# Kernel optimization log

Hardware: AMD Instinct MI355X
Metric: run time of the kernel (lower is better)

Reference implementation:

```python
import functools
import math
import jax
import jax.numpy as jnp
from jax import lax

D_MODEL = 1024
BATCH = 2
SEQ = 8192
DEPTH = 2

GRID_W = 64
CTX_LEN = 256
ROPE_THETA = 10000.0
NORM_EPS = 1e-6
NEG_INF = -1e30
BLOCK = 128
WINDOW = 128

A_HEADS = 8
A_KV_HEADS = 2
A_HEAD_DIM = 64
B_HEADS = 4
B_QK_DIM = 64
B_V_DIM = 2 * B_QK_DIM
A_Q_W = A_HEADS * A_HEAD_DIM
A_KV_W = A_KV_HEADS * A_HEAD_DIM
B_QK_W = B_HEADS * 2 * B_QK_DIM
B_V_W = B_HEADS * B_V_DIM
AB_Q_W = A_Q_W + B_QK_W
AB_IN_W = AB_Q_W + 2 * A_KV_W + B_QK_W + B_V_W
AB_OUT_W = A_Q_W + B_V_W

C_HEADS = 16
C_Q_LORA = 384
C_KV_LORA = 256
C_NOPE = 64
C_ROPE = 32
C_V = 64
C_IN_W = C_Q_LORA + C_KV_LORA + C_ROPE
C_OUT_W = C_HEADS * C_V

FFN_HIDDEN = ((8 * D_MODEL + 3 * 256 - 1) // (3 * 256)) * 256

N_EVEN = (DEPTH + 1) // 2
N_ODD = DEPTH // 2

F32 = jnp.float32


def rmsnorm(x, g):
    xf = x.astype(F32)
    y = xf * lax.rsqrt(jnp.mean(xf * xf, axis=-1, keepdims=True) + NORM_EPS)
    return (y * g.astype(F32)).astype(x.dtype)


def modulate(xn, shift, scale):
    return xn * (1.0 + scale) + shift


def joint_softmax(*logits):
    m = functools.reduce(jnp.maximum, [s.max(axis=-1, keepdims=True) for s in logits])
    e = [jnp.exp(s - m) for s in logits]
    inv = 1.0 / functools.reduce(jnp.add, [t.sum(axis=-1, keepdims=True) for t in e])
    return [t * inv for t in e]


def axial_rope_tables(rows, rot_dim):
    row = jnp.repeat(jnp.arange(rows, dtype=F32), GRID_W)
    col = jnp.tile(jnp.arange(GRID_W, dtype=F32), rows)
    axis_dim = rot_dim // 2
    inv_freq = ROPE_THETA ** (-jnp.arange(0, axis_dim, 2, dtype=F32) / axis_dim)
    ang = jnp.concatenate([row[:, None] * inv_freq, col[:, None] * inv_freq], axis=-1)
    return jnp.cos(ang), jnp.sin(ang)


def apply_axial_rope(x, tab):
    cos, sin = tab
    quarter = x.shape[-1] // 4
    xr, xc = jnp.split(x.astype(F32), 2, axis=-1)

    def rot(u, cs, sn):
        u1, u2 = jnp.split(u, 2, axis=-1)
        return jnp.concatenate([u1 * cs - u2 * sn, u2 * cs + u1 * sn], axis=-1)

    out = jnp.concatenate([
        rot(xr, cos[:, None, :quarter], sin[:, None, :quarter]),
        rot(xc, cos[:, None, quarter:], sin[:, None, quarter:])], axis=-1)
    return out.astype(x.dtype)


def to_blocks(t):
    b, n = t.shape[:2]
    return jnp.moveaxis(t.reshape(b, n // BLOCK, BLOCK, *t.shape[2:]), 1, 0)


def from_blocks(t):
    t = jnp.moveaxis(t, 0, 1)
    return t.reshape(t.shape[0], -1, *t.shape[3:])


def swiglu(h, w13, w2):
    gate, up = jnp.split(h @ w13, 2, axis=-1)
    return (jax.nn.silu(gate) * up) @ w2


def lambda_init(layer_idx):
    return 0.8 - 0.6 * math.exp(-0.3 * layer_idx)


def window_gqa_latent(q, k, v, k_ctx, v_ctx, sink):
    bsz, n, _, dh = q.shape
    nb = n // BLOCK
    g = A_HEADS // A_KV_HEADS
    scale = dh ** -0.5
    qb = q.reshape(bsz, nb, BLOCK, A_KV_HEADS, g, dh)

    def band(t):
        tp = jnp.pad(t, ((0, 0), (BLOCK, BLOCK), (0, 0), (0, 0)))
        tp = tp.reshape(bsz, nb + 2, BLOCK, A_KV_HEADS, dh)
        return jnp.concatenate([tp[:, :-2], tp[:, 1:-1], tp[:, 2:]], axis=2)

    kb, vb = band(k), band(v)
    s_loc = jnp.einsum('bnqhgd,bnkhd->bhgnqk', qb, kb).astype(F32) * scale
    s_ctx = jnp.einsum('bnqhgd,bchd->bhgnqc', qb, k_ctx).astype(F32) * scale
    qi = jnp.arange(BLOCK)[:, None]
    kj = jnp.arange(3 * BLOCK)[None, :]
    key_pos = (jnp.arange(nb)[:, None, None] - 1) * BLOCK + kj[None]
    valid = (jnp.abs(kj - BLOCK - qi) <= WINDOW)[None] & (key_pos >= 0) & (key_pos < n)
    s_loc = jnp.where(valid, s_loc, NEG_INF)
    s_sink = sink.astype(F32).reshape(1, A_KV_HEADS, g, 1, 1, 1)
    p_loc, p_ctx, _ = joint_softmax(s_loc, s_ctx, s_sink)
    o = (jnp.einsum('bhgnqk,bnkhd->bnqhgd', p_loc.astype(v.dtype), vb)
         + jnp.einsum('bhgnqc,bchd->bnqhgd', p_ctx.astype(v.dtype), v_ctx))
    return o.reshape(bsz, n, A_HEADS * dh)


def gqa_ctx(q, k, v, sink):
    bsz, t, _, dh = q.shape
    g = A_HEADS // A_KV_HEADS
    qg = q.reshape(bsz, t, A_KV_HEADS, g, dh)
    s = jnp.einsum('bqhgd,bkhd->bhgqk', qg, k).astype(F32) * dh ** -0.5
    p, _ = joint_softmax(s, sink.astype(F32).reshape(1, A_KV_HEADS, g, 1, 1))
    o = jnp.einsum('bhgqk,bkhd->bqhgd', p.astype(v.dtype), v)
    return o.reshape(bsz, t, A_HEADS * dh)


def diff_attend(q, kv_parts, lam):
    scale = q.shape[-1] ** -0.5
    logits = [jnp.einsum('bqhmd,bkhmd->bmhqk', q, k).astype(F32) * scale for k, _ in kv_parts]
    probs = joint_softmax(*logits)
    outs = [jnp.einsum('bhqk,bkhd->bqhd', (p[:, 0] - lam * p[:, 1]).astype(v.dtype), v)
            for p, (_, v) in zip(probs, kv_parts)]
    return functools.reduce(jnp.add, outs)


def diff_out(o, subln_g, lam_init):
    b, t = o.shape[:2]
    return (rmsnorm(o, subln_g) * (1.0 - lam_init)).reshape(b, t, -1)


def ab_queries(p_q):
    b, t = p_q.shape[:2]
    qa = p_q[..., :A_Q_W].reshape(b, t, A_HEADS, A_HEAD_DIM)
    qb = p_q[..., A_Q_W:].reshape(b, t, B_HEADS, 2, B_QK_DIM)
    return qa, qb


def ab_keys_values(p_kv):
    b, t = p_kv.shape[:2]
    o1 = A_KV_W
    o2 = 2 * A_KV_W
    o3 = o2 + B_QK_W
    ka = p_kv[..., :o1].reshape(b, t, A_KV_HEADS, A_HEAD_DIM)
    va = p_kv[..., o1:o2].reshape(b, t, A_KV_HEADS, A_HEAD_DIM)
    kb = p_kv[..., o2:o3].reshape(b, t, B_HEADS, 2, B_QK_DIM)
    vb = p_kv[..., o3:].reshape(b, t, B_HEADS, B_V_DIM)
    return ka, va, kb, vb


def rope_diff(t, tab):
    b, n = t.shape[:2]
    return apply_axial_rope(t.reshape(b, n, B_HEADS * 2, B_QK_DIM), tab).reshape(t.shape)


def mixer_ab(hx, hc, w_in, w_out, sink, lam_vec, subln_g, lam_init, tab, ctx_queries):
    p = hx @ w_in
    qa, qb = ab_queries(p[..., :AB_Q_W])
    ka, va, kb, vb = ab_keys_values(p[..., AB_Q_W:])
    qa, ka = apply_axial_rope(qa, tab), apply_axial_rope(ka, tab)
    qb, kb = rope_diff(qb, tab), rope_diff(kb, tab)
    if ctx_queries:
        pc = hc @ w_in
        cqa, cqb = ab_queries(pc[..., :AB_Q_W])
        cka, cva, ckb, cvb = ab_keys_values(pc[..., AB_Q_W:])
    else:
        cka, cva, ckb, cvb = ab_keys_values(hc @ w_in[:, AB_Q_W:])
    lv = lam_vec.astype(F32)
    lam = jnp.exp(jnp.sum(lv[0] * lv[1])) - jnp.exp(jnp.sum(lv[2] * lv[3])) + lam_init

    oa = window_gqa_latent(qa, ka, va, cka, cva, sink)
    ob = from_blocks(lax.map(lambda qblk: diff_attend(qblk, [(kb, vb), (ckb, cvb)], lam),
                             to_blocks(qb)))
    yx = jnp.concatenate([oa, diff_out(ob, subln_g, lam_init)], axis=-1) @ w_out
    if not ctx_queries:
        return yx, None
    oca = gqa_ctx(cqa, cka, cva, sink)
    ocb = diff_out(diff_attend(cqb, [(ckb, cvb)], lam), subln_g, lam_init)
    yc = jnp.concatenate([oca, ocb], axis=-1) @ w_out
    return yx, yc


def mla_queries(p_q, q_norm_g, wq_b):
    b, t = p_q.shape[:2]
    q = (rmsnorm(p_q, q_norm_g) @ wq_b).reshape(b, t, C_HEADS, C_NOPE + C_ROPE)
    return q[..., :C_NOPE], q[..., C_NOPE:]


def mla_keys_values(p_kv, kv_norm_g, wkv_b):
    b, t = p_kv.shape[:2]
    kv_lat, k_rope = p_kv[..., :C_KV_LORA], p_kv[..., C_KV_LORA:]
    kv = (rmsnorm(kv_lat, kv_norm_g) @ wkv_b).reshape(b, t, C_HEADS, C_NOPE + C_V)
    return kv[..., :C_NOPE], k_rope, kv[..., C_NOPE:]


def mla_attend(q_nope, q_rope, kv_parts):
    scale = (C_NOPE + C_ROPE) ** -0.5
    logits = [(jnp.einsum('bqhd,bkhd->bhqk', q_nope, kn)
               + jnp.einsum('bqhr,bkr->bhqk', q_rope, kr)).astype(F32) * scale
              for kn, kr, _ in kv_parts]
    probs = joint_softmax(*logits)
    outs = [jnp.einsum('bhqk,bkhd->bqhd', p.astype(v.dtype), v) for p, (_, _, v) in zip(probs, kv_parts)]
    return functools.reduce(jnp.add, outs)


def mixer_mla(hx, hc, w_in, q_norm_g, kv_norm_g, wq_b, wkv_b, w_out, tab, ctx_queries):
    bsz, n, _ = hx.shape
    p = hx @ w_in
    qn, qr = mla_queries(p[..., :C_Q_LORA], q_norm_g, wq_b)
    kn, kr, v = mla_keys_values(p[..., C_Q_LORA:], kv_norm_g, wkv_b)
    qr = apply_axial_rope(qr, tab)
    kr = apply_axial_rope(kr[:, :, None, :], tab)[:, :, 0, :]
    if ctx_queries:
        pc = hc @ w_in
        cqn, cqr = mla_queries(pc[..., :C_Q_LORA], q_norm_g, wq_b)
        ckn, ckr, cv = mla_keys_values(pc[..., C_Q_LORA:], kv_norm_g, wkv_b)
    else:
        ckn, ckr, cv = mla_keys_values(hc @ w_in[:, C_Q_LORA:], kv_norm_g, wkv_b)
    o = from_blocks(lax.map(lambda qs: mla_attend(qs[0], qs[1], [(kn, kr, v), (ckn, ckr, cv)]),
                            (to_blocks(qn), to_blocks(qr))))
    yx = o.reshape(bsz, n, C_OUT_W) @ w_out
    if not ctx_queries:
        return yx, None
    oc = mla_attend(cqn, cqr, [(ckn, ckr, cv)])
    yc = oc.reshape(bsz, hc.shape[1], C_OUT_W) @ w_out
    return yx, yc


def setup_inputs(seed: int = 0) -> dict:
    key = jax.random.key(seed)
    ks = jax.random.split(key, 20)

    def nrm(k, shape, scale):
        return jax.random.normal(k, shape, F32) * scale

    d = D_MODEL
    return {
        'x': nrm(ks[0], (BATCH, SEQ, d), 1.0),
        'c': nrm(ks[1], (BATCH, d), 1.0),
        'ctx': nrm(ks[2], (BATCH, CTX_LEN, d), 1.0),
        'c_ctx': nrm(ks[3], (d,), 1.0),
        'ada_w': nrm(ks[4], (DEPTH, d, 6 * d), 0.5 * d ** -0.5),
        'ada_b': nrm(ks[5], (DEPTH, 6 * d), 0.01),
        'norm_g': 1.0 + nrm(ks[6], (DEPTH, 4, d), 0.05),
        'ffn_w13': nrm(ks[7], (DEPTH, d, 2 * FFN_HIDDEN), d ** -0.5),
        'ffn_w2': nrm(ks[8], (DEPTH, FFN_HIDDEN, d), FFN_HIDDEN ** -0.5),
        'ab_w_in': nrm(ks[9], (N_EVEN, d, AB_IN_W), d ** -0.5),
        'ab_w_out': nrm(ks[10], (N_EVEN, AB_OUT_W, d), AB_OUT_W ** -0.5),
        'ab_sink': nrm(ks[11], (N_EVEN, A_HEADS), 0.5),
        'diff_lambda': nrm(ks[12], (N_EVEN, 4, B_QK_DIM), 0.1),
        'diff_subln_g': 1.0 + nrm(ks[13], (N_EVEN, B_V_DIM), 0.05),
        'mla_w_in': nrm(ks[14], (N_ODD, d, C_IN_W), d ** -0.5),
        'mla_q_norm_g': 1.0 + nrm(ks[15], (N_ODD, C_Q_LORA), 0.05),
# ... rest of the reference not shown
```

## Files before the change

kernel.hip:

```cpp
#include <hip/hip_runtime.h>
#include <hip/hip_cooperative_groups.h>
#include <cstdio>
#include <cstdint>
namespace cg = cooperative_groups;
#ifndef MK_PER_PHASE
#define MK_PER_PHASE 0
#endif
namespace pg8 {
#define PG8_LAS __attribute__((address_space(3)))
typedef unsigned short bf16_t;
typedef short bf16x8 __attribute__((ext_vector_type(8)));
typedef float f32x4 __attribute__((ext_vector_type(4)));
typedef unsigned u32x4 __attribute__((ext_vector_type(4)));
constexpr int BM = 256, BK = 64, HALF = 128, HTB = HALF * BK * 2  , STAGE_BYTES = 8 * HTB, NXCD = 8, WGM = 8;

__host__ __device__ __forceinline__ int lds_byte(int r, int c) { const int st = (r >> 4) * 2 + (c >> 5), rr = r & 15, cc = c & 31, ob = rr * 64 + cc * 2; return st * 1024 + (ob ^ (((ob >> 9) & 1) << 5)); }
__host__ __device__ __forceinline__ void stage_rc(int b, int& R, int& C) { const int st = b / 1024, sb = b % 1024, swz = sb ^ (((sb >> 9) & 1) << 5); R = (st >> 1) * 16 + swz / 64; C = (st & 1) * 32 + (swz % 64) / 2; }
__host__ __device__ __forceinline__ int perm32(int rho) { const int n = rho >> 4, i = rho & 15; return 8 * (i >> 2) + 4 * n + (i & 3); }

struct Unit { int pm, pn; };
struct Gemm { const bf16_t* A; const bf16_t* Bt; int M, N, K, lda; };

struct StaticOrder {
    int nM, nN, nwg, G, c;
    __host__ __device__ void init(int M, int N, int G_, int c_) { nM = M / BM; nN = N / BM; nwg = nM * nN; G = G_; c = c_; }
    __host__ __device__ bool next(int i, Unit& u) const {
        const long L = (long)i * G + c; if (L >= nwg) return false;
        int wgid = (int)L; { const int q = nwg / NXCD, r = nwg % NXCD, xcd = wgid % NXCD, off = wgid / NXCD; wgid = (xcd < r ? xcd * (q + 1) : r * (q + 1) + (xcd - r) * q) + off; }
        const int nig = WGM * nN, gid = wgid / nig, fm = gid * WGM, gsz = (nM - fm) < WGM ? (nM - fm) : WGM;
        u.pm = fm + ((wgid % nig) % gsz); u.pn = (wgid % nig) / gsz; return true;
    }
    __device__ __forceinline__ void a_ready(const Unit&) const {}
    __device__ __forceinline__ void done(const Unit&) const {}
};


__device__ __forceinline__ unsigned cvt_pk_bf16(float lo, float hi) { unsigned r; asm volatile("v_cvt_pk_bf16_f32 %0, %1, %2" : "=v"(r) : "v"(lo), "v"(hi)); return r; }
typedef float f32x2 __attribute__((ext_vector_type(2)));

template <class Epi, class Sched, bool ALIGN_EPI = false, bool SP2 = false>
__device__ __forceinline__ void gemm_phase(PG8_LAS unsigned char* lds, const Gemm g, const Sched& S, const Epi& E) {
    int tid_ = threadIdx.x; asm volatile("" : "+v"(tid_));
    const int tid = tid_, wid = __builtin_amdgcn_readfirstlane(tid >> 6), lane = tid & 63, wr = wid >> 2, wc = wid & 3, fr = lane & 15, fq = lane >> 4;
    const int K = g.K, nt = K / BK;
    unsigned voffA[2], voffB[2];
#pragma unroll
    for (int i = 0; i < 2; ++i) { int R, C; stage_rc(tid * 16 + i * 8192, R, C); const int Rb = Epi::PERM ? ((R & ~31) + perm32(R & 31)) : R;
        voffA[i] = (unsigned)(R * g.lda + C) * 2u; voffB[i] = (unsigned)(Rb * K + C) * 2u; }
    const size_t kstep = (size_t)(BK * 2);
    const size_t hstep = (size_t)HALF * K * 2;
    const size_t tstep = 2 * hstep; const size_t hstepA = (size_t)HALF * g.lda * 2, tstepA = 2 * hstepA;
    const unsigned ldsw = (unsigned)wid * 1024u;
    const int aoff = lds_byte(wr * 64 + fr, fq * 8), boff = lds_byte(wc * 32 + fr, fq * 8);
#define PG8_SA(b, h) (((b) * 2 + (h)) * HTB)
#define PG8_SB(b, h) ((4 + (b) * 2 + (h)) * HTB)
#define PG8_STAGE(bufoff, gbase, voff) do { _Pragma("unroll") for (int _i = 0; _i < 2; ++_i) \
        __builtin_amdgcn_global_load_lds((const unsigned*)((const char*)(gbase) + (voff)[_i]), (PG8_LAS unsigned*)(lds + (bufoff) + ldsw + _i * 8192), 16, 0, 0); } while (0)
#define PG8_LDA(dst, b, h) do { _Pragma("unroll") for (int m = 0; m < 4; ++m) _Pragma("unroll") for (int k = 0; k < 2; ++k) dst[m][k] = *(const PG8_LAS bf16x8*)(lds + PG8_SA(b, h) + aoff + m * 2048 + k * 1024); } while (0)
#define PG8_LDB(dst, b, h) do { _Pragma("unroll") for (int n = 0; n < 2; ++n) _Pragma("unroll") for (int k = 0; k < 2; ++k) dst[n][k] = *(const PG8_LAS bf16x8*)(lds + PG8_SB(b, h) + boff + n * 2048 + k * 1024); } while (0)
#define PG8_MMA(ai, bj, At, Bt) do { __builtin_amdgcn_s_setprio(1); _Pragma("unroll") for (int m = 0; m < 4; ++m) _Pragma("unroll") for (int n = 0; n < 2; ++n) _Pragma("unroll") for (int k = 0; k < 2; ++k) \
        acc[ai][bj][m][n] = __builtin_amdgcn_mfma_f32_16x16x32_bf16(Bt[n][k], At[m][k], acc[ai][bj][m][n], 0, 0, 0); __builtin_amdgcn_s_setprio(0); } while (0)
#define PG8_WAIT_V(n) asm volatile("s_waitcnt vmcnt(" #n ")" ::: "memory")
#define PG8_WAIT_L(n) asm volatile("s_waitcnt lgkmcnt(" #n ")" ::: "memory")
#define PG8_BAR __builtin_amdgcn_s_barrier()
#define PG8_SCHED __builtin_amdgcn_sched_barrier(0)
    Unit cur, nxt; int ui = 0;
    if (!S.next(0, cur)) return;
    f32x4 acc[2][2][4][2];
#pragma unroll
    for (int a = 0; a < 2; ++a)
#pragma unroll
        for (int b = 0; b < 2; ++b)
#pragma unroll
            for (int m = 0; m < 4; ++m)
#pragma unroll
                for (int n = 0; n < 2; ++n) acc[a][b][m][n] = (f32x4){0.f, 0.f, 0.f, 0.f};
    bf16x8 At[4][2], B0[2][2], B1[2][2];
    const char* cA = (const char*)g.A + (size_t)cur.pm * tstepA; const char* cB = (const char*)g.Bt + (size_t)cur.pn * tstep;
    S.a_ready(cur);
    if constexpr (SP2) {
        PG8_STAGE(PG8_SB(0, 0), cB, voffB); PG8_STAGE(PG8_SB(0, 1), cB + hstep, voffB); PG8_STAGE(PG8_SA(0, 0), cA, voffA); PG8_STAGE(PG8_SA(0, 1), cA + hstepA, voffA);
        if (wr == 1) PG8_BAR;
        PG8_WAIT_V(2); PG8_BAR;
        PG8_STAGE(PG8_SB(1, 0), cB + kstep, voffB); PG8_STAGE(PG8_SA(1, 0), cA + kstep, voffA); PG8_STAGE(PG8_SB(1, 1), cB + hstep + kstep, voffB);
        PG8_WAIT_V(6); PG8_BAR;
    } else {
        PG8_STAGE(PG8_SB(0, 0), cB, voffB); PG8_STAGE(PG8_SA(0, 0), cA, voffA); PG8_STAGE(PG8_SB(0, 1), cB + hstep, voffB); PG8_STAGE(PG8_SA(0, 1), cA + hstepA, voffA);
        if (wr == 1) PG8_BAR;
        PG8_WAIT_V(4); PG8_BAR;
        PG8_STAGE(PG8_SB(1, 0), cB + kstep, voffB); PG8_STAGE(PG8_SA(1, 0), cA + kstep, voffA); PG8_STAGE(PG8_SB(1, 1), cB + hstep + kstep, voffB);
        PG8_WAIT_V(6); PG8_BAR;
    }
    for (;;) {
        const bool has_next = S.next(ui + 1, nxt);
        const char* nA = has_next ? (const char*)g.A + (size_t)nxt.pm * tstepA : cA; const char* nB = has_next ? (const char*)g.Bt + (size_t)nxt.pn * tstep : cB;
        for (int t = 0; t < nt; t += 2) {
            const bool last = (t == nt - 2);
            const char* a1 = cA + (size_t)(t + 1) * kstep;
            const char* a2 = last ? nA : cA + (size_t)(t + 2) * kstep; const char* b2 = last ? nB : cB + (size_t)(t + 2) * kstep;
            const char* a3 = a2 + kstep; const char* b3 = b2 + kstep;
            if (last && has_next) S.a_ready(nxt);
            if constexpr (SP2) {
            PG8_LDB(B0, 0, 0); PG8_LDB(B1, 0, 1); PG8_SCHED; PG8_LDA(At, 0, 0); PG8_STAGE(PG8_SA(1, 1), a1 + hstepA, voffA);
            PG8_WAIT_V(8); PG8_WAIT_L(0); PG8_BAR; PG8_MMA(0, 0, At, B0); PG8_MMA(0, 1, At, B1); PG8_BAR; PG8_SCHED;
            PG8_LDA(At, 0, 1); PG8_STAGE(PG8_SB(0, 0), b2, voffB); PG8_STAGE(PG8_SB(0, 1), b2 + hstep, voffB); PG8_STAGE(PG8_SA(0, 0), a2, voffA);
            PG8_WAIT_V(8); PG8_WAIT_L(0); PG8_BAR; PG8_MMA(1, 0, At, B0); PG8_MMA(1, 1, At, B1); PG8_BAR; PG8_SCHED;
            PG8_LDB(B0, 1, 0); PG8_LDB(B1, 1, 1); PG8_SCHED; PG8_LDA(At, 1, 0); PG8_STAGE(PG8_SA(0, 1), a2 + hstepA, voffA);
            PG8_WAIT_V(8); PG8_WAIT_L(0); PG8_BAR; PG8_MMA(0, 0, At, B0); PG8_MMA(0, 1, At, B1); PG8_BAR; PG8_SCHED;
            PG8_LDA(At, 1, 1); PG8_STAGE(PG8_SB(1, 0), b3, voffB); PG8_STAGE(PG8_SB(1, 1), b3 + hstep, voffB); PG8_STAGE(PG8_SA(1, 0), a3, voffA);
            PG8_WAIT_V(8); PG8_WAIT_L(0); PG8_BAR; PG8_MMA(1, 0, At, B0); PG8_MMA(1, 1, At, B1); PG8_BAR; PG8_SCHED;
// ... 22 lines not shown
#pragma unroll
        for (int a = 0; a < 2; ++a)
#pragma unroll
            for (int b = 0; b < 2; ++b)
#pragma unroll
                for (int m = 0; m < 4; ++m)
#pragma unroll
                    for (int n = 0; n < 2; ++n) acc[a][b][m][n] = (f32x4){0.f, 0.f, 0.f, 0.f};
        cur = nxt; cA = nA; cB = nB; ++ui;
        if constexpr (ALIGN_EPI) { if (wr == 1) PG8_BAR; }
    }
    PG8_WAIT_V(0);
    if constexpr (!ALIGN_EPI) { if (wr == 0) PG8_BAR; }
    PG8_BAR;
    if constexpr (Epi::AFTER_DRAIN) { E.fused(acc, cur, wr, wc, fr, fq, lds, wid, lane); S.done(cur); }
#undef PG8_SA
#undef PG8_SB
#undef PG8_STAGE
#undef PG8_LDA
#undef PG8_LDB
#undef PG8_MMA
#undef PG8_WAIT_V
#undef PG8_WAIT_L
#undef PG8_BAR
#undef PG8_SCHED
}
}

#define DI __device__ __forceinline__
typedef pg8::bf16_t bf16_t;
// ... 20 lines not shown
constexpr size_t OFF_W = 5 * MiB;
constexpr size_t W_ABIN = OFF_W;
constexpr size_t W_ABOUT = W_ABIN + (size_t)2304 * 1024 * 2;
constexpr size_t W_13 = W_ABOUT + (size_t)1024 * 1024 * 2;
constexpr size_t W_2 = W_13 + (size_t)2 * 5632 * 1024 * 2;
constexpr size_t W_MIN = W_2 + (size_t)2 * 1024 * 2816 * 2;
constexpr size_t W_QB = W_MIN + (size_t)768 * 1024 * 2;
constexpr size_t W_KVB = W_QB + (size_t)1536 * 384 * 2;
constexpr size_t W_MOUT = W_KVB + (size_t)2048 * 256 * 2;
constexpr size_t W_END = W_MOUT + (size_t)1024 * 1024 * 2;
constexpr size_t OFF_HXR = 52 * MiB;
constexpr size_t OFF_YR = 85 * MiB;
constexpr size_t OFF_BIG = 151 * MiB;
constexpr size_t WS_END = OFF_BIG + (size_t)RT * FH * 2;
static_assert(W_END <= OFF_HXR && WS_END <= 256 * MiB, "ws map");
constexpr size_t OFF_QL = OFF_HXR, OFF_KVL = OFF_HXR + (size_t)RT * 384 * 2;

#define XB_TMO      128
#define XB_XCNT(j)  (256  + 64 * (j))
#define XB_XSUB(j)  (1280 + 64 * (j))
#define XB_XGEN(j)  (2304 + 64 * (j))
#define XB_TOP      3328
#define XB_TOPGEN   3392
#define XCD_BAR_WORDS 3456
#define XB_SPIN_CAP (1u << 18)

__device__ __forceinline__ unsigned xb_ld(unsigned* p)              { return __hip_atomic_load(p, __ATOMIC_RELAXED, __HIP_MEMORY_SCOPE_AGENT); }
__device__ __forceinline__ unsigned xb_add(unsigned* p, unsigned v) { return __hip_atomic_fetch_add(p, v, __ATOMIC_RELAXED, __HIP_MEMORY_SCOPE_AGENT); }
__device__ __forceinline__ unsigned xb_xcc_id() { return (unsigned)__builtin_amdgcn_s_getreg((3 << 11) | 20) & 0xFu; }
#define XB_SPIN(cond, bar) do { unsigned _sp = 0; while (cond) { __builtin_amdgcn_s_sleep(1); \
// ... 161 lines not shown
                        const f32x4 o0 = v0 * cs - v1 * sn, o1 = v1 * cs + v0 * sn; v0 = o0; v1 = o1;
                    }
                    v0 = v0 * sc; v1 = v1 * sc;
                    bf16_t* p = O + (size_t)row * 1536 + cb + wc * 32 + 4 * fq;
                    u32x2 w0, w1; w0.x = pg8::cvt_pk_bf16(v0[0], v0[1]); w0.y = pg8::cvt_pk_bf16(v0[2], v0[3]); w1.x = pg8::cvt_pk_bf16(v1[0], v1[1]); w1.y = pg8::cvt_pk_bf16(v1[2], v1[3]);
                    *(u32x2*)p = w0; *(u32x2*)(p + 16) = w1;
                }
        }
    }
};

template <class Epi>
DI void run_gemm(LAS unsigned char* lds, const bf16_t* A, int lda, const bf16_t* Bt, int M, int N, int K, const Epi& E) {
    int bx_ = blockIdx.x; asm volatile("" : "+s"(bx_));
    asm volatile("" : "+s"(M), "+s"(N), "+s"(K), "+s"(lda));
    pg8::Gemm g{A, Bt, M, N, K, lda}; pg8::StaticOrder S; S.init(M, N, (int)gridDim.x, bx_);
    pg8::gemm_phase<Epi, pg8::StaticOrder, true, true>(lds, g, S, E);
}

namespace att {
using bf16x8 = __attribute__((ext_vector_type(8))) short;
using s16x4 = __attribute__((ext_vector_type(4))) short;
using f32x16 = __attribute__((ext_vector_type(16))) float;
#define SBAR() __builtin_amdgcn_sched_barrier(0)
#define LBAR() asm volatile("s_waitcnt lgkmcnt(0)\n\ts_barrier" ::: "memory")
constexpr float THR = 11.5f, NEGBIG = -1e30f;
DI int crow(int r, int hi) { return (r & 3) + 8 * (r >> 2) + 4 * hi; }
DI unsigned cvtpk(float lo, float hi) { unsigned r; asm volatile("v_cvt_pk_bf16_f32 %0, %1, %2" : "=v"(r) : "v"(lo), "v"(hi)); return r; }
DI int kswz64(int row, int colB) { return row * 128 + (colB ^ (((row >> 1) & 7) << 4)); }
DI int kswz32(int row, int chunk) { return row * 64 + ((chunk ^ ((row >> 2) & 3)) << 4); }

DI void partialSM(f32x16& p0, f32x16& p1, float& m_reg, float& mn, float& alpha) {
// ... 10 lines not shown
    for (int r = 0; r < 16; ++r) { p0[r] = p0[r] - mn; p1[r] = p1[r] - mn; }
#pragma unroll
    for (int r = 0; r < 16; ++r) p0[r] = __builtin_amdgcn_exp2f(p0[r]);
}
DI void finishSM(f32x16& p0, f32x16& p1, float alpha, float& l_reg, bf16x8& pa0, bf16x8& pa1, bf16x8& pa2, bf16x8& pa3) {
#pragma unroll
    for (int r = 0; r < 16; ++r) p1[r] = __builtin_amdgcn_exp2f(p1[r]);
    float ps = 0;
#pragma unroll
    for (int r = 0; r < 16; ++r) ps += p0[r];
#pragma unroll
    for (int r = 0; r < 16; ++r) ps += p1[r];
    { auto rr = __builtin_amdgcn_permlane32_swap(__float_as_uint(ps), __float_as_uint(ps), false, false);
      ps = __uint_as_float(rr[0]) + __uint_as_float(rr[1]); }
    l_reg = l_reg * alpha + ps;
#define PK4(P, BASE, OUT) do { unsigned a0 = cvtpk(P[BASE + 0], P[BASE + 1]), a1 = cvtpk(P[BASE + 2], P[BASE + 3]);   \
    unsigned b0 = cvtpk(P[BASE + 4], P[BASE + 5]), b1 = cvtpk(P[BASE + 6], P[BASE + 7]);                              \
    auto r0 = __builtin_amdgcn_permlane32_swap(a0, b0, false, false); auto r1 = __builtin_amdgcn_permlane32_swap(a1, b1, false, false); \
    u32x4 w = {r0[0], r1[0], r0[1], r1[1]}; OUT = __builtin_bit_cast(bf16x8, w); } while (0)
    PK4(p0, 0, pa0); PK4(p0, 8, pa1); PK4(p1, 0, pa2); PK4(p1, 8, pa3);
#undef PK4
}
template <int DK2>
DI void qkt(f32x16& p0, f32x16& p1, const char* K1b, const char* K2b, const bf16x8* qr, int r32, int hi) {
    p0 = f32x16{}; p1 = f32x16{};
#pragma unroll
    for (int d0 = 0; d0 < 4; ++d0) { const int cb = d0 * 32 + hi * 16;
        const bf16x8 b0 = *reinterpret_cast<const bf16x8*>(K1b + kswz64(r32, cb));
        const bf16x8 b1 = *reinterpret_cast<const bf16x8*>(K1b + kswz64(32 + r32, cb));
        p0 = __builtin_amdgcn_mfma_f32_32x32x16_bf16(b0, qr[d0], p0, 0, 0, 0);
        p1 = __builtin_amdgcn_mfma_f32_32x32x16_bf16(b1, qr[d0], p1, 0, 0, 0); }
    if constexpr (DK2 > 0) {
#pragma unroll
        for (int d0 = 0; d0 < 2; ++d0) { const int ch = d0 * 2 + hi;
            const bf16x8 b0 = *reinterpret_cast<const bf16x8*>(K2b + kswz32(r32, ch));
            const bf16x8 b1 = *reinterpret_cast<const bf16x8*>(K2b + kswz32(32 + r32, ch));
            p0 = __builtin_amdgcn_mfma_f32_32x32x16_bf16(b0, qr[4 + d0], p0, 0, 0, 0);
            p1 = __builtin_amdgcn_mfma_f32_32x32x16_bf16(b1, qr[4 + d0], p1, 0, 0, 0); }
    }
}
DI void wmask(f32x16& p0, f32x16& p1, int kp, int qp, int hi) {
#pragma unroll
    for (int r = 0; r < 16; ++r) { const int d0 = kp + crow(r, hi) - qp, d1 = d0 + 32;
        if (d0 > 128 || d0 < -128) p0[r] = NEGBIG;
        if (d1 > 128 || d1 < -128) p1[r] = NEGBIG; }
}
template <int NC> DI int v_st(int k, int c) { const int kk = (k & ~0xC) | ((k & 4) << 1) | ((k & 8) >> 1); return ((kk >> 3) * NC + (c >> 5)) * 512 + ((kk & 7) * 32 + (c & 31)) * 2; }
DI int v_rd_base(int lane) { return ((lane & 3) << 3) | (((lane >> 2) & 3) << 6) | (((lane >> 4) & 1) << 5) | (((lane >> 5) & 1) << 8); }
template <int OFF> DI s16x4 tr_read(int vb) { s16x4 r; asm volatile("ds_read_b64_tr_b16 %0, %1 offset:%2" : "=&v"(r) : "v"(vb), "i"(OFF) : "memory"); return r; }
template <int NC, int D0> DI void pv_one(f32x16& od, int vb, bf16x8 pa0, bf16x8 pa1, bf16x8 pa2, bf16x8 pa3) {
    constexpr int KS = 2 * NC * 512, HF = NC * 512, B0 = D0 * 512;
    const s16x4 l0 = tr_read<B0 + 0 * KS>(vb), h0 = tr_read<B0 + 0 * KS + HF>(vb), l1 = tr_read<B0 + 1 * KS>(vb), h1 = tr_read<B0 + 1 * KS + HF>(vb);
    const s16x4 l2 = tr_read<B0 + 2 * KS>(vb), h2 = tr_read<B0 + 2 * KS + HF>(vb), l3 = tr_read<B0 + 3 * KS>(vb), h3 = tr_read<B0 + 3 * KS + HF>(vb);
    asm volatile("s_waitcnt lgkmcnt(0)" ::: "memory"); SBAR();
#define PKV(L, H) (bf16x8){L[0], L[1], L[2], L[3], H[0], H[1], H[2], H[3]}
    od = __builtin_amdgcn_mfma_f32_32x32x16_bf16(pa0, PKV(l0, h0), od, 0, 0, 0);
    od = __builtin_amdgcn_mfma_f32_32x32x16_bf16(pa1, PKV(l1, h1), od, 0, 0, 0);
    od = __builtin_amdgcn_mfma_f32_32x32x16_bf16(pa2, PKV(l2, h2), od, 0, 0, 0);
    od = __builtin_amdgcn_mfma_f32_32x32x16_bf16(pa3, PKV(l3, h3), od, 0, 0, 0);
#undef PKV
}
template <int NC> DI void pv_all(f32x16* o, int vb, bf16x8 pa0, bf16x8 pa1, bf16x8 pa2, bf16x8 pa3) {
    pv_one<NC, 0>(o[0], vb, pa0, pa1, pa2, pa3); pv_one<NC, 1>(o[1], vb, pa0, pa1, pa2, pa3);
    if constexpr (NC == 4) { pv_one<NC, 2>(o[2], vb, pa0, pa1, pa2, pa3); pv_one<NC, 3>(o[3], vb, pa0, pa1, pa2, pa3); }
}

struct Job {
    const bf16_t* Q; int ldq;
    const bf16_t* K1; int ldk1;
    const bf16_t* K2; int ldk2;
    const bf16_t* V; int ldv;
    int row1, nt1, row2, nt2;
    int win, qpos0, kpos0;
    float m0, l0;
    int omode;
    bf16_t* Ob; int ldo;
    float* Of; int ldf;
    float lam; const float* subg;
};
// ... 103 lines not shown
}

DI float wave_sum(float v) {
#pragma unroll
    for (int o = 1; o < 64; o <<= 1) v += __shfl_xor(v, o);
    return v;
}
DI unsigned pk2(float lo, float hi) { return pg8::cvt_pk_bf16(lo, hi); }

struct RowOp {
    const float* rin_lat; const float* rin_ctx;
    const float* Y; const float* gY; const float* gate;
    float* rout_lat; float* rout_ctx;
    const float* gN; const float* shift; const float* scale; bf16_t* H;
    int nrows;
};
DI void rowop_phase(const RowOp& P, int gw, int ngw, int lane) {
    for (int row = gw; row < P.nrows; row += ngw) {
        const int g = row < SEQ ? 0 : (row < RL ? 1 : 2);
        const float* xin = row < RL ? P.rin_lat + (size_t)row * DM : P.rin_ctx + (size_t)(row - RL) * DM;
        f32x4 x[4];
#pragma unroll
        for (int j = 0; j < 4; ++j) x[j] = *(const f32x4*)(xin + 4 * lane + 256 * j);
        if (P.Y) {
            f32x4 y[4]; float ss = 0.f;
#pragma unroll
            for (int j = 0; j < 4; ++j) { y[j] = *(const f32x4*)(P.Y + (size_t)row * DM + 4 * lane + 256 * j); ss += (y[j][0] * y[j][0] + y[j][1] * y[j][1]) + (y[j][2] * y[j][2] + y[j][3] * y[j][3]); }
            const float rstd = 1.0f / sqrtf(wave_sum(ss) * (1.0f / DM) + EPS);
#pragma unroll
            for (int j = 0; j < 4; ++j) { const f32x4 gy = *(const f32x4*)(P.gY + 4 * lane + 256 * j), gt = *(const f32x4*)(P.gate + g * 6144 + 4 * lane + 256 * j);
                x[j] = x[j] + gt * ((y[j] * rstd) * gy); }
        }
        float* xo = row < RL ? (P.rout_lat ? P.rout_lat + (size_t)row * DM : nullptr) : (P.rout_ctx ? P.rout_ctx + (size_t)(row - RL) * DM : nullptr);
        if (xo) {
#pragma unroll
            for (int j = 0; j < 4; ++j) *(f32x4*)(xo + 4 * lane + 256 * j) = x[j];
        }
        if (P.H) {
            float ss = 0.f;
#pragma unroll
            for (int j = 0; j < 4; ++j) ss += (x[j][0] * x[j][0] + x[j][1] * x[j][1]) + (x[j][2] * x[j][2] + x[j][3] * x[j][3]);
            const float rstd = 1.0f / sqrtf(wave_sum(ss) * (1.0f / DM) + EPS);
// ... 215 lines not shown
#endif
#define REP(n) _Pragma("unroll 1") for (int rep_ = 0; rep_ < ((((REPMASK) >> (n)) & 1) ? 2 : 1); ++rep_)
#define IN(k) phase_in(k)
    if (threadIdx.x < 2) ((volatile LAS unsigned*)(lds + LDS_ST_OFF))[threadIdx.x] = 0u;
    __syncthreads();
    if (phase_in(0) && phase_in(1)) { const Args Ab = load_args(); (void)xcd_barrier_post((unsigned*)(Ab.ws + OFF_BAR), (volatile LAS unsigned*)(lds + LDS_ST_OFF)); }
    if (phase_in(-7)) cg::this_grid().sync();
#define SEAM(k) do { if (IN(k) && IN((k) + 1)) { const Args Ab = load_args(); XcdBarrier bar_; bar_.bar = (unsigned*)(Ab.ws + OFF_BAR); bar_.x = xb_xcc_id(); bar_.st = (volatile LAS unsigned*)(lds + LDS_ST_OFF); xcd_barrier(bar_); } } while (0)
#define FRESH() const Args A = load_args(); unsigned char* ws = A.ws; (void)ws; int tid_ = threadIdx.x; asm volatile("" : "+v"(tid_)); \
    const int lane = tid_ & 63, ngw = (int)gridDim.x * NWAVES, gw = fresh_bx() * NWAVES + __builtin_amdgcn_readfirstlane(tid_ >> 6); (void)lane; (void)gw; (void)ngw; \
    float* mod = (float*)(ws + OFF_MOD); bf16_t* HX = (bf16_t*)(ws + OFF_HXR); float* Y = (float*)(ws + OFF_YR); float* XSC = (float*)(ws + OFF_XSC); const float* normg = A.in[6]; \
    (void)mod; (void)HX; (void)Y; (void)XSC; (void)normg

    if (IN(0) && EN(0)) REP(0) { FRESH(); prologue_phase(A, lds); } SEAM(0);
    if (IN(1) && EN(1)) REP(1) {
        FRESH(); RowOp P{A.in[0], A.in[2], nullptr, nullptr, nullptr, nullptr, nullptr, normg, mod + 0 * 1024, mod + 1 * 1024, HX, RT};
        rowop_phase(P, gw, ngw, lane);
    } SEAM(1);
#pragma unroll 1
    for (int l = 0; l < 2; ++l) {
        const int pb = l == 0 ? 4 : 13;
        if (l == 0) {
            if (IN(2) && EN(2)) REP(2) { FRESH(); EpiQKV E{(bf16_t*)(ws + OFF_BIG), (const float*)(ws + OFF_TAB_AB)}; run_gemm(lds, HX, DM, (const bf16_t*)(ws + W_ABIN), RT, ABW, DM, E); } SEAM(2);
            if (IN(3) && EN(3)) REP(3) { FRESH(); attn_layer0_phase(A, (char*)lds_raw); } SEAM(3);
        } else {
            if (IN(9) && EN(9)) REP(9) { FRESH(); EpiF32 E{(float*)(ws + OFF_BIG), 768}; run_gemm(lds, HX, DM, (const bf16_t*)(ws + W_MIN), RT, 768, DM, E); } SEAM(9);
            if (IN(10) && EN(10)) REP(10) { FRESH(); mla_prep_phase((const float*)(ws + OFF_BIG), A.in[15], A.in[16], (const float*)(ws + OFF_TAB_C), (bf16_t*)(ws + OFF_QL), (bf16_t*)(ws + OFF_KVL), (bf16_t*)(ws + OFF_KR), gw, ngw, lane); } SEAM(10);
            if (IN(11) && EN(11)) REP(11) {
                { FRESH(); EpiMlaQ E{(bf16_t*)(ws + OFF_YR), (const float*)(ws + OFF_TAB_C)}; run_gemm(lds, (const bf16_t*)(ws + OFF_QL), 384, (const bf16_t*)(ws + W_QB), RL, 1536, 384, E); }
                { FRESH(); EpiBf16P E{(bf16_t*)(ws + OFF_BIG), 2048}; run_gemm(lds, (const bf16_t*)(ws + OFF_KVL), 256, (const bf16_t*)(ws + W_KVB), RT, 2048, 256, E); }
            } SEAM(11);
            if (IN(12) && EN(12)) REP(12) { FRESH(); attn_mla_phase(A, (char*)lds_raw); } SEAM(12);
        }
        const int M_l = l == 0 ? RT : RL;
        if (IN(pb) && EN(4)) REP(4) { FRESH(); EpiF32 E{Y, DM}; run_gemm(lds, HX  , DM, (const bf16_t*)(ws + (l == 0 ? W_ABOUT : W_MOUT)), M_l, DM, DM, E); } SEAM(pb);
        if (IN(pb + 1) && EN(5)) REP(5) {
            FRESH(); const float* modl = mod + (size_t)l * 3 * 6144;
            RowOp P{l == 0 ? A.in[0] : A.out, l == 0 ? A.in[2] : XSC, Y, normg + (l * 4 + 1) * DM, modl + 2 * 1024, A.out, XSC,
                    normg + (l * 4 + 2) * DM, modl + 3 * 1024, modl + 4 * 1024, HX, M_l};
            rowop_phase(P, gw, ngw, lane);
        } SEAM(pb + 1);
        if (IN(pb + 2) && EN(6)) REP(6) { FRESH(); EpiSwiGLU E{(bf16_t*)(ws + OFF_BIG), FH}; run_gemm(lds, HX, DM, (const bf16_t*)(ws + W_13) + (size_t)l * 5632 * 1024, M_l, 5632, DM, E); } SEAM(pb + 2);
        if (IN(pb + 3) && EN(7)) REP(7) { FRESH(); EpiF32 E{Y, DM}; run_gemm(lds, (const bf16_t*)(ws + OFF_BIG), FH, (const bf16_t*)(ws + W_2) + (size_t)l * 1024 * FH, M_l, DM, FH, E); } SEAM(pb + 3);
        if (IN(pb + 4) && EN(8)) REP(8) {
            FRESH(); const float* modl = mod + (size_t)l * 3 * 6144; const float* mod1 = mod + (size_t)3 * 6144;
            RowOp P{A.out, XSC, Y, normg + (l * 4 + 3) * DM, modl + 5 * 1024, A.out, l == 0 ? XSC : nullptr,
                    normg + 4 * DM, mod1 + 0 * 1024, mod1 + 1 * 1024, l == 0 ? HX : nullptr, M_l};
            rowop_phase(P, gw, ngw, lane);
        }
        if (l == 0) SEAM(8);
    }
#undef IN
#undef SEAM
#undef FRESH
}

extern "C" void kernel_launch(void* const* d_in, const int* in_sizes, int n_in, void* d_out, int out_size, void* d_ws, size_t ws_size, hipStream_t stream) {
    static int grid = 0;
    if (grid == 0) {
        if (n_in != 20 || in_sizes[0] != RL * DM || out_size != RL * DM || ws_size < WS_END) { fprintf(stderr, "kernel_launch: unexpected shapes (n_in %d, in0 %d, out %d, ws %zu)\n", n_in, n_in > 0 ? in_sizes[0] : -1, out_size, ws_size); grid = -1; return; }
        int dev = 0, cus = 0, per_cu = 0;
        if (hipGetDevice(&dev) != hipSuccess || hipDeviceGetAttribute(&cus, hipDeviceAttributeMultiprocessorCount, dev) != hipSuccess) { grid = -1; return; }
// ... 20 lines not shown
```

Before: 2.638 ms.

## Split-K the context-row tail GEMMs and rework attention PV/P packing

For layer 0, the out-projection and FFN down-projection GEMMs now cover only the latent rows with the normal path. The context tail rows are computed as a split-K GEMM into float32 partial slices, which the following row-op phase sums. This targets tail underutilisation, since the 512 context rows give too few tiles to fill the GPU. Separately, the attention kernel drops a permlane swap when packing P, removes the matching V LDS permutation, and batches transposed V reads for two output blocks before their MFMAs. The split-K path adds extra partial-sum traffic.

```diff
diff --git a/kernel.hip b/kernel.hip
--- a/kernel.hip
+++ b/kernel.hip
@@ -19,7 +19,7 @@
 __host__ __device__ __forceinline__ int perm32(int rho) { const int n = rho >> 4, i = rho & 15; return 8 * (i >> 2) + 4 * n + (i & 3); }
 
 struct Unit { int pm, pn; };
-struct Gemm { const bf16_t* A; const bf16_t* Bt; int M, N, K, lda; };
+struct Gemm { const bf16_t* A; const bf16_t* Bt; int M, N, K, lda, ldb, csplit; };
 
 struct StaticOrder {
     int nM, nN, nwg, G, c;
@@ -46,9 +46,9 @@
     unsigned voffA[2], voffB[2];
 #pragma unroll
     for (int i = 0; i < 2; ++i) { int R, C; stage_rc(tid * 16 + i * 8192, R, C); const int Rb = Epi::PERM ? ((R & ~31) + perm32(R & 31)) : R;
-        voffA[i] = (unsigned)(R * g.lda + C) * 2u; voffB[i] = (unsigned)(Rb * K + C) * 2u; }
+        voffA[i] = (unsigned)(R * g.lda + C) * 2u; voffB[i] = (unsigned)(Rb * g.ldb + C) * 2u; }
     const size_t kstep = (size_t)(BK * 2);
-    const size_t hstep = (size_t)HALF * K * 2;
+    const size_t hstep = (size_t)HALF * g.ldb * 2;
     const size_t tstep = 2 * hstep; const size_t hstepA = (size_t)HALF * g.lda * 2, tstepA = 2 * hstepA;
     const unsigned ldsw = (unsigned)wid * 1024u;
     const int aoff = lds_byte(wr * 64 + fr, fq * 8), boff = lds_byte(wc * 32 + fr, fq * 8);
@@ -76,7 +76,10 @@
 #pragma unroll
                 for (int n = 0; n < 2; ++n) acc[a][b][m][n] = (f32x4){0.f, 0.f, 0.f, 0.f};
     bf16x8 At[4][2], B0[2][2], B1[2][2];
-    const char* cA = (const char*)g.A + (size_t)cur.pm * tstepA; const char* cB = (const char*)g.Bt + (size_t)cur.pn * tstep;
+    const size_t kcb = (size_t)K * 2;
+#define PG8_AOF(u) ((const char*)g.A + (size_t)(u).pm * tstepA + (g.csplit ? (size_t)((u).pn / g.csplit) * kcb : (size_t)0))
+#define PG8_BOF(u) ((const char*)g.Bt + (size_t)(g.csplit ? (u).pn % g.csplit : (u).pn) * tstep + (g.csplit ? (size_t)((u).pn / g.csplit) * kcb : (size_t)0))
+    const char* cA = PG8_AOF(cur); const char* cB = PG8_BOF(cur);
     S.a_ready(cur);
     if constexpr (SP2) {
         PG8_STAGE(PG8_SB(0, 0), cB, voffB); PG8_STAGE(PG8_SB(0, 1), cB + hstep, voffB); PG8_STAGE(PG8_SA(0, 0), cA, voffA); PG8_STAGE(PG8_SA(0, 1), cA + hstepA, voffA);
@@ -93,7 +96,7 @@
     }
     for (;;) {
         const bool has_next = S.next(ui + 1, nxt);
-        const char* nA = has_next ? (const char*)g.A + (size_t)nxt.pm * tstepA : cA; const char* nB = has_next ? (const char*)g.Bt + (size_t)nxt.pn * tstep : cB;
+        const char* nA = has_next ? PG8_AOF(nxt) : cA; const char* nB = has_next ? PG8_BOF(nxt) : cB;
         for (int t = 0; t < nt; t += 2) {
             const bool last = (t == nt - 2);
             const char* a1 = cA + (size_t)(t + 1) * kstep;
@@ -146,6 +149,8 @@
     if constexpr (!ALIGN_EPI) { if (wr == 0) PG8_BAR; }
     PG8_BAR;
     if constexpr (Epi::AFTER_DRAIN) { E.fused(acc, cur, wr, wc, fr, fq, lds, wid, lane); S.done(cur); }
+#undef PG8_AOF
+#undef PG8_BOF
 #undef PG8_SA
 #undef PG8_SB
 #undef PG8_STAGE
@@ -196,6 +201,8 @@
 constexpr size_t OFF_BIG = 151 * MiB;
 constexpr size_t WS_END = OFF_BIG + (size_t)RT * FH * 2;
 static_assert(W_END <= OFF_HXR && WS_END <= 256 * MiB, "ws map");
+constexpr size_t OFF_TAIL = 242 * MiB;
+static_assert(OFF_TAIL >= WS_END && OFF_TAIL + 7 * 2 * MiB <= 256 * MiB, "split-K slices");
 constexpr size_t OFF_QL = OFF_HXR, OFF_KVL = OFF_HXR + (size_t)RT * 384 * 2;
 
 #define XB_TMO      128
@@ -387,8 +394,34 @@
 DI void run_gemm(LAS unsigned char* lds, const bf16_t* A, int lda, const bf16_t* Bt, int M, int N, int K, const Epi& E) {
     int bx_ = blockIdx.x; asm volatile("" : "+s"(bx_));
     asm volatile("" : "+s"(M), "+s"(N), "+s"(K), "+s"(lda));
-    pg8::Gemm g{A, Bt, M, N, K, lda}; pg8::StaticOrder S; S.init(M, N, (int)gridDim.x, bx_);
+    pg8::Gemm g{A, Bt, M, N, K, lda, K, 0}; pg8::StaticOrder S; S.init(M, N, (int)gridDim.x, bx_);
     pg8::gemm_phase<Epi, pg8::StaticOrder, true, true>(lds, g, S, E);
+}
+
+struct EpiSplitF32 {
+    static constexpr bool PERM = false, AFTER_DRAIN = false;
+    float* P0; float* P1; int n0; int csplit;
+    DI void operator()(const f32x4 (&acc)[2][2][4][2], const pg8::Unit& u, int wr, int wc, int fr_, int fq_) const {
+        int fr = fr_, fq = fq_; asm volatile("" : "+v"(fr), "+v"(fq));
+        const int chunk = u.pn / csplit;
+        float* O = chunk < n0 ? P0 + (size_t)chunk * (512 * 1024) : P1 + (size_t)(chunk - n0) * (512 * 1024);
+        const int row0 = u.pm * 256 + wr * 64 + fr, col0 = (u.pn % csplit) * 256 + wc * 32 + 4 * fq;
+#pragma unroll
+        for (int ai = 0; ai < 2; ++ai)
+#pragma unroll
+            for (int m = 0; m < 4; ++m) { float* rowp = O + (size_t)(row0 + ai * 128 + m * 16) * 1024 + col0;
+#pragma unroll
+                for (int bj = 0; bj < 2; ++bj)
+#pragma unroll
+                    for (int n = 0; n < 2; ++n) *(f32x4*)(rowp + bj * 128 + n * 16) = acc[ai][bj][m][n]; }
+    }
+};
+DI void run_gemm_splitk(LAS unsigned char* lds, const bf16_t* A, int lda, const bf16_t* Bt, int ldb, int M, int Nreal, int Kc, int nsplit, float* P0, float* P1, int n0) {
+    int bx_ = blockIdx.x; asm volatile("" : "+s"(bx_));
+    int Nv = Nreal * nsplit; asm volatile("" : "+s"(M), "+s"(Nv), "+s"(Kc), "+s"(lda), "+s"(ldb));
+    pg8::Gemm g{A, Bt, M, Nv, Kc, lda, ldb, Nreal / 256}; pg8::StaticOrder S; S.init(M, Nv, (int)gridDim.x, bx_);
+    EpiSplitF32 E{P0, P1, n0, Nreal / 256};
+    pg8::gemm_phase<EpiSplitF32, pg8::StaticOrder, true, true>(lds, g, S, E);
 }
 
 namespace att {
@@ -429,10 +462,8 @@
     { auto rr = __builtin_amdgcn_permlane32_swap(__float_as_uint(ps), __float_as_uint(ps), false, false);
       ps = __uint_as_float(rr[0]) + __uint_as_float(rr[1]); }
     l_reg = l_reg * alpha + ps;
-#define PK4(P, BASE, OUT) do { unsigned a0 = cvtpk(P[BASE + 0], P[BASE + 1]), a1 = cvtpk(P[BASE + 2], P[BASE + 3]);   \
-    unsigned b0 = cvtpk(P[BASE + 4], P[BASE + 5]), b1 = cvtpk(P[BASE + 6], P[BASE + 7]);                              \
-    auto r0 = __builtin_amdgcn_permlane32_swap(a0, b0, false, false); auto r1 = __builtin_amdgcn_permlane32_swap(a1, b1, false, false); \
-    u32x4 w = {r0[0], r1[0], r0[1], r1[1]}; OUT = __builtin_bit_cast(bf16x8, w); } while (0)
+#define PK4(P, BASE, OUT) do { u32x4 w = {cvtpk(P[BASE + 0], P[BASE + 1]), cvtpk(P[BASE + 2], P[BASE + 3]), cvtpk(P[BASE + 4], P[BASE + 5]), cvtpk(P[BASE + 6], P[BASE + 7])}; \
+    OUT = __builtin_bit_cast(bf16x8, w); } while (0)
     PK4(p0, 0, pa0); PK4(p0, 8, pa1); PK4(p1, 0, pa2); PK4(p1, 8, pa3);
 #undef PK4
 }
@@ -460,24 +491,29 @@
         if (d0 > 128 || d0 < -128) p0[r] = NEGBIG;
         if (d1 > 128 || d1 < -128) p1[r] = NEGBIG; }
 }
-template <int NC> DI int v_st(int k, int c) { const int kk = (k & ~0xC) | ((k & 4) << 1) | ((k & 8) >> 1); return ((kk >> 3) * NC + (c >> 5)) * 512 + ((kk & 7) * 32 + (c & 31)) * 2; }
+template <int NC> DI int v_st(int k, int c) { const int kk = k;     return ((kk >> 3) * NC + (c >> 5)) * 512 + ((kk & 7) * 32 + (c & 31)) * 2; }
 DI int v_rd_base(int lane) { return ((lane & 3) << 3) | (((lane >> 2) & 3) << 6) | (((lane >> 4) & 1) << 5) | (((lane >> 5) & 1) << 8); }
-template <int OFF> DI s16x4 tr_read(int vb) { s16x4 r; asm volatile("ds_read_b64_tr_b16 %0, %1 offset:%2" : "=&v"(r) : "v"(vb), "i"(OFF) : "memory"); return r; }
-template <int NC, int D0> DI void pv_one(f32x16& od, int vb, bf16x8 pa0, bf16x8 pa1, bf16x8 pa2, bf16x8 pa3) {
-    constexpr int KS = 2 * NC * 512, HF = NC * 512, B0 = D0 * 512;
-    const s16x4 l0 = tr_read<B0 + 0 * KS>(vb), h0 = tr_read<B0 + 0 * KS + HF>(vb), l1 = tr_read<B0 + 1 * KS>(vb), h1 = tr_read<B0 + 1 * KS + HF>(vb);
-    const s16x4 l2 = tr_read<B0 + 2 * KS>(vb), h2 = tr_read<B0 + 2 * KS + HF>(vb), l3 = tr_read<B0 + 3 * KS>(vb), h3 = tr_read<B0 + 3 * KS + HF>(vb);
-    asm volatile("s_waitcnt lgkmcnt(0)" ::: "memory"); SBAR();
+typedef short v4i16_t __attribute__((ext_vector_type(4)));
+DI s16x4 vtr(int addr) { return __builtin_bit_cast(s16x4, __builtin_amdgcn_ds_read_tr16_b64_v4i16((LAS v4i16_t*)(unsigned)addr)); }
+template <int NC, int DB> DI void pv_two(f32x16* o, int vb, bf16x8 pa0, bf16x8 pa1, bf16x8 pa2, bf16x8 pa3) {
+    constexpr int KS = 2 * NC * 512, HF = NC * 512;
+    s16x4 vl[2][4], vh[2][4];
+#pragma unroll
+    for (int d = 0; d < 2; ++d)
+#pragma unroll
+        for (int ks = 0; ks < 4; ++ks) { vl[d][ks] = vtr(vb + (DB + d) * 512 + ks * KS); vh[d][ks] = vtr(vb + (DB + d) * 512 + ks * KS + HF); }
 #define PKV(L, H) (bf16x8){L[0], L[1], L[2], L[3], H[0], H[1], H[2], H[3]}
-    od = __builtin_amdgcn_mfma_f32_32x32x16_bf16(pa0, PKV(l0, h0), od, 0, 0, 0);
-    od = __builtin_amdgcn_mfma_f32_32x32x16_bf16(pa1, PKV(l1, h1), od, 0, 0, 0);
-    od = __builtin_amdgcn_mfma_f32_32x32x16_bf16(pa2, PKV(l2, h2), od, 0, 0, 0);
-    od = __builtin_amdgcn_mfma_f32_32x32x16_bf16(pa3, PKV(l3, h3), od, 0, 0, 0);
+#pragma unroll
+    for (int d = 0; d < 2; ++d) {
+        o[DB + d] = __builtin_amdgcn_mfma_f32_32x32x16_bf16(pa0, PKV(vl[d][0], vh[d][0]), o[DB + d], 0, 0, 0);
+        o[DB + d] = __builtin_amdgcn_mfma_f32_32x32x16_bf16(pa1, PKV(vl[d][1], vh[d][1]), o[DB + d], 0, 0, 0);
+        o[DB + d] = __builtin_amdgcn_mfma_f32_32x32x16_bf16(pa2, PKV(vl[d][2], vh[d][2]), o[DB + d], 0, 0, 0);
+        o[DB + d] = __builtin_amdgcn_mfma_f32_32x32x16_bf16(pa3, PKV(vl[d][3], vh[d][3]), o[DB + d], 0, 0, 0); }
 #undef PKV
 }
 template <int NC> DI void pv_all(f32x16* o, int vb, bf16x8 pa0, bf16x8 pa1, bf16x8 pa2, bf16x8 pa3) {
-    pv_one<NC, 0>(o[0], vb, pa0, pa1, pa2, pa3); pv_one<NC, 1>(o[1], vb, pa0, pa1, pa2, pa3);
-    if constexpr (NC == 4) { pv_one<NC, 2>(o[2], vb, pa0, pa1, pa2, pa3); pv_one<NC, 3>(o[3], vb, pa0, pa1, pa2, pa3); }
+    pv_two<NC, 0>(o, vb, pa0, pa1, pa2, pa3);
+    if constexpr (NC == 4) pv_two<NC, 2>(o, vb, pa0, pa1, pa2, pa3);
 }
 
 struct Job {
@@ -611,6 +647,7 @@
     float* rout_lat; float* rout_ctx;
     const float* gN; const float* shift; const float* scale; bf16_t* H;
     int nrows;
+    const float* yp0; int nsplit;
 };
 DI void rowop_phase(const RowOp& P, int gw, int ngw, int lane) {
     for (int row = gw; row < P.nrows; row += ngw) {
@@ -621,8 +658,18 @@
         for (int j = 0; j < 4; ++j) x[j] = *(const f32x4*)(xin + 4 * lane + 256 * j);
         if (P.Y) {
             f32x4 y[4]; float ss = 0.f;
-#pragma unroll
-            for (int j = 0; j < 4; ++j) { y[j] = *(const f32x4*)(P.Y + (size_t)row * DM + 4 * lane + 256 * j); ss += (y[j][0] * y[j][0] + y[j][1] * y[j][1]) + (y[j][2] * y[j][2] + y[j][3] * y[j][3]); }
+            if (P.nsplit > 0 && row >= RL) {
+#pragma unroll
+                for (int j = 0; j < 4; ++j) y[j] = (f32x4){0.f, 0.f, 0.f, 0.f};
+                for (int c = 0; c < P.nsplit; ++c) { const float* sl = P.yp0 + (size_t)c * (512 * 1024) + (size_t)(row - RL) * DM + 4 * lane;
+#pragma unroll
+                    for (int j = 0; j < 4; ++j) y[j] = y[j] + *(const f32x4*)(sl + 256 * j); }
+            } else {
+#pragma unroll
+                for (int j = 0; j < 4; ++j) y[j] = *(const f32x4*)(P.Y + (size_t)row * DM + 4 * lane + 256 * j);
+            }
+#pragma unroll
+            for (int j = 0; j < 4; ++j) ss += (y[j][0] * y[j][0] + y[j][1] * y[j][1]) + (y[j][2] * y[j][2] + y[j][3] * y[j][3]);
             const float rstd = 1.0f / sqrtf(wave_sum(ss) * (1.0f / DM) + EPS);
 #pragma unroll
             for (int j = 0; j < 4; ++j) { const f32x4 gy = *(const f32x4*)(P.gY + 4 * lane + 256 * j), gt = *(const f32x4*)(P.gate + g * 6144 + 4 * lane + 256 * j);
@@ -868,7 +915,7 @@
 
     if (IN(0) && EN(0)) REP(0) { FRESH(); prologue_phase(A, lds); } SEAM(0);
     if (IN(1) && EN(1)) REP(1) {
-        FRESH(); RowOp P{A.in[0], A.in[2], nullptr, nullptr, nullptr, nullptr, nullptr, normg, mod + 0 * 1024, mod + 1 * 1024, HX, RT};
+        FRESH(); RowOp P{A.in[0], A.in[2], nullptr, nullptr, nullptr, nullptr, nullptr, normg, mod + 0 * 1024, mod + 1 * 1024, HX, RT, nullptr, 0};
         rowop_phase(P, gw, ngw, lane);
     } SEAM(1);
 #pragma unroll 1
@@ -887,19 +934,21 @@
             if (IN(12) && EN(12)) REP(12) { FRESH(); attn_mla_phase(A, (char*)lds_raw); } SEAM(12);
         }
         const int M_l = l == 0 ? RT : RL;
-        if (IN(pb) && EN(4)) REP(4) { FRESH(); EpiF32 E{Y, DM}; run_gemm(lds, HX  , DM, (const bf16_t*)(ws + (l == 0 ? W_ABOUT : W_MOUT)), M_l, DM, DM, E); } SEAM(pb);
+        if (IN(pb) && EN(4)) REP(4) { FRESH(); EpiF32 E{Y, DM}; run_gemm(lds, HX  , DM, (const bf16_t*)(ws + (l == 0 ? W_ABOUT : W_MOUT)), RL, DM, DM, E);
+            if (l == 0) run_gemm_splitk(lds, HX + (size_t)RL * DM, DM, (const bf16_t*)(ws + W_ABOUT), DM, RT - RL, DM, 256, 4, (float*)(ws + OFF_TAIL), nullptr, 4); } SEAM(pb);
         if (IN(pb + 1) && EN(5)) REP(5) {
             FRESH(); const float* modl = mod + (size_t)l * 3 * 6144;
             RowOp P{l == 0 ? A.in[0] : A.out, l == 0 ? A.in[2] : XSC, Y, normg + (l * 4 + 1) * DM, modl + 2 * 1024, A.out, XSC,
-                    normg + (l * 4 + 2) * DM, modl + 3 * 1024, modl + 4 * 1024, HX, M_l};
+                    normg + (l * 4 + 2) * DM, modl + 3 * 1024, modl + 4 * 1024, HX, M_l, (const float*)(ws + OFF_TAIL), l == 0 ? 4 : 0};
             rowop_phase(P, gw, ngw, lane);
         } SEAM(pb + 1);
         if (IN(pb + 2) && EN(6)) REP(6) { FRESH(); EpiSwiGLU E{(bf16_t*)(ws + OFF_BIG), FH}; run_gemm(lds, HX, DM, (const bf16_t*)(ws + W_13) + (size_t)l * 5632 * 1024, M_l, 5632, DM, E); } SEAM(pb + 2);
-        if (IN(pb + 3) && EN(7)) REP(7) { FRESH(); EpiF32 E{Y, DM}; run_gemm(lds, (const bf16_t*)(ws + OFF_BIG), FH, (const bf16_t*)(ws + W_2) + (size_t)l * 1024 * FH, M_l, DM, FH, E); } SEAM(pb + 3);
+        if (IN(pb + 3) && EN(7)) REP(7) { FRESH(); EpiF32 E{Y, DM}; run_gemm(lds, (const bf16_t*)(ws + OFF_BIG), FH, (const bf16_t*)(ws + W_2) + (size_t)l * 1024 * FH, RL, DM, FH, E);
+            if (l == 0) run_gemm_splitk(lds, (const bf16_t*)(ws + OFF_BIG) + (size_t)RL * FH, FH, (const bf16_t*)(ws + W_2), FH, RT - RL, DM, 1408, 2, (float*)(ws + OFF_TAIL), nullptr, 2); } SEAM(pb + 3);
         if (IN(pb + 4) && EN(8)) REP(8) {
             FRESH(); const float* modl = mod + (size_t)l * 3 * 6144; const float* mod1 = mod + (size_t)3 * 6144;
             RowOp P{A.out, XSC, Y, normg + (l * 4 + 3) * DM, modl + 5 * 1024, A.out, l == 0 ? XSC : nullptr,
-                    normg + 4 * DM, mod1 + 0 * 1024, mod1 + 1 * 1024, l == 0 ? HX : nullptr, M_l};
+                    normg + 4 * DM, mod1 + 0 * 1024, mod1 + 1 * 1024, l == 0 ? HX : nullptr, M_l, (const float*)(ws + OFF_TAIL), l == 0 ? 2 : 0};
             rowop_phase(P, gw, ngw, lane);
         }
         if (l == 0) SEAM(8);
```

Measured after the change: 2.564 ms. 1.03x faster.
